# Kernel optimization log

Hardware: AMD Instinct MI355X
Metric: run time of the kernel (lower is better)

The kernel has to match this reference:

```python
"""Hybrid parallel-branch decoder trunk (2 layers), conditioned on a per-sequence vector.

Each layer (pre-RMSNorm, adaLN shift/scale/gate from c on every sub-layer):
  x = x + 1/2 * (1+g1) * SwiGLU(mod1(RMSNorm(x)))                      # macaron half-step FFN #1
  h = mod2(RMSNorm(x)); one combined projection h @ w_in -> columns for
      [RG-LRU x | RG-LRU gelu gate | stick-breaking qkv | FoX qkv | FoX forget logits | 3 merge gates]
      A: causal depthwise conv(4) -> RG-LRU scan, times gelu gate      (1024 ch, 16 blocks)
      B: stick-breaking attention, strictly causal, no softmax / no PE (8 heads x 64)
      C: forgetting attention (softmax + cumulative log-forget bias)    (8 heads x 64)
      each branch projected to D_MODEL, merged by per-channel sigmoid gates, then w_o
  x = x + (1+g2) * mixer_out
  x = x + 1/2 * (1+g3) * SwiGLU(mod3(RMSNorm(x)))                      # macaron half-step FFN #2
Final: RMSNorm with adaLN shift/scale from c.
Inputs: x (BATCH, SEQ, D_MODEL) f32, c (BATCH, D_MODEL) f32, per-layer weights stacked on a leading DEPTH axis.
Output: (BATCH, SEQ, D_MODEL).
"""
import jax, jax.numpy as jnp
from jax import lax
import numpy as np

D_MODEL = 1024
BATCH = 16
SEQ = 2048
DEPTH = 2

RG_WIDTH = 1024
RG_BLOCKS = 16
RG_BLOCK_DIM = RG_WIDTH // RG_BLOCKS
CONV_WIDTH = 4
RG_C = 8.0
SB_HEADS = 8
SB_HEAD_DIM = 64
SB_WIDTH = SB_HEADS * SB_HEAD_DIM
FOX_HEADS = 8
FOX_HEAD_DIM = 64
FOX_WIDTH = FOX_HEADS * FOX_HEAD_DIM
N_BRANCHES = 3
D_FF = 2816
Q_BLOCK = 128
N_SUBLAYERS = 3
EPS = 1e-6
IN_SIZES = (RG_WIDTH, RG_WIDTH, 3 * SB_WIDTH, 3 * FOX_WIDTH, FOX_HEADS, N_BRANCHES * D_MODEL)
N_IN = sum(IN_SIZES)


def _rmsnorm(x, gain):
    x32 = x.astype(jnp.float32)
    y = x32 * lax.rsqrt(jnp.mean(x32 * x32, axis=-1, keepdims=True) + EPS)
    return y.astype(x.dtype) * gain


def _modulate(h, shift, scale):
    return h * (1.0 + scale[:, None, :]) + shift[:, None, :]


def _swiglu(h, w1, w3, w2):
    return (jax.nn.silu(h @ w1) * (h @ w3)) @ w2


def _causal_depthwise_conv(x, w, b):
    y = lax.conv_general_dilated(
        x, w[:, None, :].astype(x.dtype), window_strides=(1,), padding=[(CONV_WIDTH - 1, 0)],
        dimension_numbers=('NWC', 'WIO', 'NWC'), feature_group_count=x.shape[-1])
    return y + b


def _block_diag(x, w, b):
    bsz, slen, _ = x.shape
    xb = x.reshape(bsz, slen, RG_BLOCKS, RG_BLOCK_DIM)
    return jnp.einsum('bsnd,nde->bsne', xb, w).reshape(bsz, slen, RG_WIDTH) + b


def _rg_lru(x, w_a, b_a, w_x, b_x, lam):
    x32 = x.astype(jnp.float32)
    r = jax.nn.sigmoid(_block_diag(x, w_a, b_a).astype(jnp.float32))
    i = jax.nn.sigmoid(_block_diag(x, w_x, b_x).astype(jnp.float32))
    log_a = -RG_C * r * jax.nn.softplus(-lam.astype(jnp.float32))
    a = jnp.exp(log_a)
    u = jnp.sqrt(-jnp.expm1(2.0 * log_a)) * (i * x32)

    def combine(left, right):
        a_l, b_l = left
        a_r, b_r = right
        return a_l * a_r, a_r * b_l + b_r

    _, h = lax.associative_scan(combine, (a, u), axis=1)
    return h.astype(x.dtype)


def _split_qkv(t, n_heads, head_dim):
    bsz, slen, _ = t.shape
    t = t.reshape(bsz, slen, 3, n_heads, head_dim).transpose(2, 0, 3, 1, 4)
    return t[0], t[1], t[2]


def _merge_heads(o):
    bsz, nh, slen, hd = o.shape
    return o.transpose(0, 2, 1, 3).reshape(bsz, slen, nh * hd)


def _stick_breaking_attention(q, k, v):
    slen, hd = q.shape[2], q.shape[3]
    scale = hd ** -0.5
    outs = []
    for blk in range(slen // Q_BLOCK):
        q0, q1 = blk * Q_BLOCK, (blk + 1) * Q_BLOCK
        z = jnp.einsum('bhqd,bhkd->bhqk', q[:, :, q0:q1], k[:, :, :q1],
                       preferred_element_type=jnp.float32) * scale
        t_idx = q0 + jnp.arange(Q_BLOCK)[:, None]
        s_idx = jnp.arange(q1)[None, :]
        strict = s_idx < t_idx
        log_keep = jnp.where(strict, jax.nn.log_sigmoid(-z), 0.0)
        suffix = lax.cumsum(log_keep, axis=3, reverse=True) - log_keep
        w = jnp.where(strict, jnp.exp(jax.nn.log_sigmoid(z) + suffix), 0.0)
        outs.append(jnp.einsum('bhqk,bhkd->bhqd', w.astype(v.dtype), v[:, :, :q1]))
    return jnp.concatenate(outs, axis=2)


def _forgetting_attention(q, k, v, log_f):
    slen, hd = q.shape[2], q.shape[3]
    scale = hd ** -0.5
    cum = lax.cumsum(log_f, axis=2)
    outs = []
    for blk in range(slen // Q_BLOCK):
        q0, q1 = blk * Q_BLOCK, (blk + 1) * Q_BLOCK
        z = jnp.einsum('bhqd,bhkd->bhqk', q[:, :, q0:q1], k[:, :, :q1],
                       preferred_element_type=jnp.float32) * scale
        z = z + cum[:, :, q0:q1, None] - cum[:, :, None, :q1]
        causal = jnp.arange(q1)[None, :] <= (q0 + jnp.arange(Q_BLOCK)[:, None])
        p = jax.nn.softmax(jnp.where(causal, z, -jnp.inf), axis=-1)
        outs.append(jnp.einsum('bhqk,bhkd->bhqd', p.astype(v.dtype), v[:, :, :q1]))
    return jnp.concatenate(outs, axis=2)


def _hybrid_mixer(h, w_in, conv_w, conv_b, rg_wa, rg_ba, rg_wx, rg_bx, rg_lam, fox_bf, merge_b,
                  w_rg, w_sb, w_fox, w_o):
    bsz, slen, _ = h.shape
    proj = h @ w_in
    cuts = np.cumsum(IN_SIZES)[:-1].tolist()
    rg_x, rg_gate, sb_qkv, fox_qkv, fox_f, merge = jnp.split(proj, cuts, axis=-1)
    xa = _causal_depthwise_conv(rg_x, conv_w, conv_b)
    ya = jax.nn.gelu(rg_gate) * _rg_lru(xa, rg_wa, rg_ba, rg_wx, rg_bx, rg_lam)
    q_b, k_b, v_b = _split_qkv(sb_qkv, SB_HEADS, SB_HEAD_DIM)
    yb = _merge_heads(_stick_breaking_attention(q_b, k_b, v_b))
    q_c, k_c, v_c = _split_qkv(fox_qkv, FOX_HEADS, FOX_HEAD_DIM)
    log_f = jax.nn.log_sigmoid((fox_f + fox_bf).astype(jnp.float32)).transpose(0, 2, 1)
    yc = _merge_heads(_forgetting_attention(q_c, k_c, v_c, log_f))
    g = jax.nn.sigmoid(merge + merge_b).reshape(bsz, slen, N_BRANCHES, D_MODEL)
    mixed = g[:, :, 0] * (ya @ w_rg) + g[:, :, 1] * (yb @ w_sb) + g[:, :, 2] * (yc @ w_fox)
    return mixed @ w_o


def setup_inputs(seed: int = 0) -> dict:
    key = jax.random.key(seed)
    ks = jax.random.split(key, 32)
    f32 = jnp.float32
    L, D = DEPTH, D_MODEL

    def nrm(k, shape, fan_in, mult=1.0):
        return jax.random.normal(k, shape, f32) * (mult * fan_in ** -0.5)

    def gain(k, shape):
        return 1.0 + 0.01 * jax.random.normal(k, shape, f32)

    def small(k, shape):
        return 0.01 * jax.random.normal(k, shape, f32)

    a_c = jax.random.uniform(ks[12], (L, RG_WIDTH), f32, 0.9, 0.999)
    a = a_c ** (1.0 / RG_C)
    rg_lam = jnp.log(a) - jnp.log1p(-a)
    return {
        "x": jax.random.normal(ks[0], (BATCH, SEQ, D), f32),
        "c": jax.random.normal(ks[1], (BATCH, D), f32),
        "ffn1_norm": gain(ks[2], (L, D)),
        "ffn1_w1": nrm(ks[3], (L, D, D_FF), D),
        "ffn1_w3": nrm(ks[4], (L, D, D_FF), D),
        "ffn1_w2": nrm(ks[5], (L, D_FF, D), D_FF),
        "mix_norm": gain(ks[6], (L, D)),
        "w_in": nrm(ks[7], (L, D, N_IN), D),
        "conv_w": nrm(ks[8], (L, CONV_WIDTH, RG_WIDTH), CONV_WIDTH),
        "conv_b": small(ks[9], (L, RG_WIDTH)),
        "rg_wa": nrm(ks[10], (L, RG_BLOCKS, RG_BLOCK_DIM, RG_BLOCK_DIM), RG_BLOCK_DIM),
        "rg_ba": small(ks[11], (L, RG_WIDTH)),
        "rg_wx": nrm(ks[13], (L, RG_BLOCKS, RG_BLOCK_DIM, RG_BLOCK_DIM), RG_BLOCK_DIM),
        "rg_bx": small(ks[14], (L, RG_WIDTH)),
        "rg_lam": rg_lam,
        "fox_bf": jax.random.uniform(ks[15], (L, FOX_HEADS), f32, 2.0, 5.0),
        "merge_b": small(ks[16], (L, N_BRANCHES * D)),
        "w_rg": nrm(ks[17], (L, RG_WIDTH, D), RG_WIDTH),
        "w_sb": nrm(ks[18], (L, SB_WIDTH, D), SB_WIDTH),
        "w_fox": nrm(ks[19], (L, FOX_WIDTH, D), FOX_WIDTH),
        "w_o": nrm(ks[20], (L, D, D), D),
        "ffn2_norm": gain(ks[21], (L, D)),
        "ffn2_w1": nrm(ks[22], (L, D, D_FF), D),
        "ffn2_w3": nrm(ks[23], (L, D, D_FF), D),
        "ffn2_w2": nrm(ks[24], (L, D_FF, D), D_FF),
        "ada_w": nrm(ks[25], (L, D, N_SUBLAYERS * 3 * D), D, 0.1),
        "ada_b": small(ks[26], (L, N_SUBLAYERS * 3 * D)),
        "final_norm": gain(ks[27], (D,)),
        "final_ada_w": nrm(ks[28], (D, 2 * D), D, 0.1),
        "final_ada_b": small(ks[29], (2 * D,)),
    }


def reference(x, c, ffn1_norm, ffn1_w1, ffn1_w3, ffn1_w2, mix_norm, w_in, conv_w, conv_b,
              rg_wa, rg_ba, rg_wx, rg_bx, rg_lam, fox_bf, merge_b, w_rg, w_sb, w_fox, w_o,
              ffn2_norm, ffn2_w1, ffn2_w3, ffn2_w2, ada_w, ada_b, final_norm, final_ada_w,
              final_ada_b):
    bsz = x.shape[0]
    c_act = jax.nn.silu(c)
    for l in range(DEPTH):
        mod = (c_act @ ada_w[l] + ada_b[l]).reshape(bsz, N_SUBLAYERS, 3, D_MODEL)
        h = _modulate(_rmsnorm(x, ffn1_norm[l]), mod[:, 0, 0], mod[:, 0, 1])
        x = x + 0.5 * (1.0 + mod[:, 0, 2])[:, None, :] * _swiglu(h, ffn1_w1[l], ffn1_w3[l], ffn1_w2[l])
        h = _modulate(_rmsnorm(x, mix_norm[l]), mod[:, 1, 0], mod[:, 1, 1])
        y = _hybrid_mixer(h, w_in[l], conv_w[l], conv_b[l], rg_wa[l], rg_ba[l], rg_wx[l], rg_bx[l],
                          rg_lam[l], fox_bf[l], merge_b[l], w_rg[l], w_sb[l], w_fox[l], w_o[l])
        x = x + (1.0 + mod[:, 1, 2])[:, None, :] * y
        h = _modulate(_rmsnorm(x, ffn2_norm[l]), mod[:, 2, 0], mod[:, 2, 1])
        x = x + 0.5 * (1.0 + mod[:, 2, 2])[:, None, :] * _swiglu(h, ffn2_w1[l], ffn2_w3[l], ffn2_w2[l])
    fm = (c_act @ final_ada_w + final_ada_b).reshape(bsz, 2, D_MODEL)
    return _modulate(_rmsnorm(x, final_norm), fm[:, 0], fm[:, 1])
```

## Files before the change

### kernel.hip

```cpp
#include <hip/hip_runtime.h>
#include <hip/hip_cooperative_groups.h>
#include <cstdio>
#include <cstdint>
namespace cg = cooperative_groups;
#ifndef SKIPM
#define SKIPM 0
#endif
#define RUN(bit) (fwd != 0 || !((SKIPM) >> (bit) & 1))
#ifndef REPM
#define REPM 0
#endif
#define REP(bit) (((REPM) >> (bit)) & 1)

#define LAS __attribute__((address_space(3)))
#define DI __device__ __forceinline__
typedef unsigned short bf16_t;
typedef short bf16x8 __attribute__((ext_vector_type(8)));
typedef short s16x4 __attribute__((ext_vector_type(4)));
typedef float f32x4 __attribute__((ext_vector_type(4)));
typedef float f32x16 __attribute__((ext_vector_type(16)));
typedef unsigned u32x4 __attribute__((ext_vector_type(4)));
typedef unsigned u32x2 __attribute__((ext_vector_type(2)));

constexpr int NB = 16, SEQ = 2048, DM = 1024, DFF = 2816, M = NB * SEQ, PP = 5120  , NADA = 9216;
// ... 3 lines not shown
constexpr float C2 = 0.125f * LOG2E;
constexpr size_t MiB = 1u << 20;
constexpr size_t WS_MOD = 1 * MiB;
constexpr size_t WS_FM = WS_MOD + (size_t)2 * NB * NADA * 4;
constexpr size_t WS_LOGF = 3 * MiB;
constexpr size_t WS_GSCR = 4 * MiB;
constexpr size_t WS_WUP1 = 36 * MiB;
constexpr size_t WS_WDN1 = 47 * MiB;
constexpr size_t WS_WUP2 = 53 * MiB;
constexpr size_t WS_WDN2 = 64 * MiB;
constexpr size_t WS_WIN = 70 * MiB;
constexpr size_t WS_WG = 80 * MiB;
constexpr size_t WS_WM = 86 * MiB;
constexpr size_t WS_WO = 90 * MiB;
constexpr size_t WS_XB = 92 * MiB;
constexpr size_t WS_DLAST = 332 * MiB;
constexpr size_t WS_PROJ = 156 * MiB;
constexpr size_t WS_HID = 156 * MiB;
constexpr size_t WS_END = 476 * MiB;
constexpr int LDS_BYTES = 147456;

struct Params { const float* in[30]; float* out; unsigned char* ws; };
typedef const __attribute__((address_space(4))) Params* KP;
__device__ __forceinline__ KP kparams() { KP q = (KP)__builtin_amdgcn_kernarg_segment_ptr(); asm volatile("" : "+s"(q)); return q; }

DI unsigned cvtpk(float lo, float hi) { typedef float f2 __attribute__((ext_vector_type(2))); typedef __bf16 b2 __attribute__((ext_vector_type(2))); f2 v = {lo, hi}; b2 b = __builtin_convertvector(v, b2); return __builtin_bit_cast(unsigned, b); }
DI float bf_lo(unsigned w) { return __uint_as_float(w << 16); }
DI float bf_hi(unsigned w) { return __uint_as_float(w & 0xffff0000u); }
DI float bf1(bf16_t v) { return __uint_as_float(((unsigned)v) << 16); }
DI bf16_t f2bf(float f) { return (bf16_t)(cvtpk(f, 0.f) & 0xffffu); }
DI float fexp2(float x) { return __builtin_amdgcn_exp2f(x); }
DI float flog2(float x) { return __builtin_amdgcn_logf(x); }
DI float frcp(float x) { return __builtin_amdgcn_rcpf(x); }
DI float sigmoidf(float v) { return frcp(1.f + fexp2(-v * LOG2E)); }
DI int opaque_tid() { int t = threadIdx.x; asm volatile("" : "+v"(t)); return t; }
DI float wave_sum(float v) {
#pragma unroll
    for (int o = 1; o < 64; o <<= 1) v += __shfl_xor(v, o);
    return v;
}
#define MFMA32(a, b, c) __builtin_amdgcn_mfma_f32_32x32x16_bf16((a), (b), (c), 0, 0, 0)
#define MFMA16(a, b, c) __builtin_amdgcn_mfma_f32_16x16x32_bf16((a), (b), (c), 0, 0, 0)

namespace pg8 {
constexpr int BM = 256, BK = 64, HALF = 128, HTB = HALF * BK * 2, STAGE_BYTES = 8 * HTB, NXCD = 8, WGM = 8;
DI int lds_byte(int r, int c) { const int st = (r >> 4) * 2 + (c >> 5), rr = r & 15, cc = c & 31, ob = rr * 64 + cc * 2; return st * 1024 + (ob ^ (((ob >> 9) & 1) << 5)); }
DI void stage_rc(int b, int& R, int& C) { const int st = b / 1024, sb = b % 1024, swz = sb ^ (((sb >> 9) & 1) << 5); R = (st >> 1) * 16 + swz / 64; C = (st & 1) * 32 + (swz % 64) / 2; }
DI int perm32(int rho) { const int n = rho >> 4, i = rho & 15; return 8 * (i >> 2) + 4 * n + (i & 3); }

enum { MODE_SWIGLU = 0, MODE_RESID = 1, MODE_PROJ = 2, MODE_GATE = 3, MODE_BRANCH = 4 };
struct Unit { const char* A; const char* B; unsigned lda, ldb; int nt, mode, pm, pn, aux; };
struct EpiCtx { bf16_t* hid; bf16_t* proj; bf16_t* hbuf; const float* mod; const float* merge_b; bf16_t* gscr; int dry; };

DI void tile_of(int L, int nM, int nN, int& pm, int& pn) {
    const int nwg = nM * nN; int wgid = L;
    { const int q = nwg / NXCD, r = nwg % NXCD, xcd = wgid % NXCD, off = wgid / NXCD; wgid = (xcd < r ? xcd * (q + 1) : r * (q + 1) + (xcd - r) * q) + off; }
    const int nig = WGM * nN, gid = wgid / nig, fm = gid * WGM, gsz = (nM - fm) < WGM ? (nM - fm) : WGM;
    pm = fm + ((wgid % nig) % gsz); pn = (wgid % nig) / gsz;
}

struct Sched {
    int kind, G, c, sub;
    const char *A0, *B0, *A1, *B1;
    DI bool next(int i, Unit& u) const {
        if (kind == 0) { const long L = (long)i * G + c; if (L >= 128 * 22) return false; tile_of((int)L, 128, 22, u.pm, u.pn);
            u.lda = 2048u; u.ldb = 2048u; u.A = A0 + (size_t)u.pm * 256 * 2048; u.B = B0 + (size_t)u.pn * 256 * 2048; u.nt = 16; u.mode = MODE_SWIGLU; u.aux = 0; return true; }
        if (kind == 1) { const long L = (long)i * G + c; if (L >= 128 * 4) return false; tile_of((int)L, 128, 4, u.pm, u.pn);
            u.lda = 5632u; u.ldb = 5632u; u.A = A0 + (size_t)u.pm * 256 * 5632; u.B = B0 + (size_t)u.pn * 256 * 5632; u.nt = 44; u.mode = MODE_RESID; u.aux = sub; return true; }
        if (kind == 2) { const long L = (long)i * G + c; if (L >= 128 * 20) return false; tile_of((int)L, 128, 20, u.pm, u.pn);
            u.lda = 2048u; u.ldb = 2048u; u.A = A0 + (size_t)u.pm * 256 * 2048; u.B = B0 + (size_t)u.pn * 256 * 2048; u.nt = 16; u.mode = MODE_PROJ; u.aux = 0; return true; }
        if (kind == 3) { if (i != 0) return false; tile_of(c, 128, 4, u.pm, u.pn); const int j = sub; u.aux = j;
            u.lda = 2048u; u.ldb = 2048u; u.A = A0 + (size_t)u.pm * 256 * 2048; u.B = B0 + (size_t)(j * 1024 + u.pn * 256) * 2048; u.nt = 16; u.mode = MODE_GATE; return true; }
        if (kind == 5) { if (i != 0) return false; tile_of(c, 128, 4, u.pm, u.pn); const int j = sub; u.aux = j;
            const int acol = (j == 0) ? 1024 : (j == 1 ? 2048 : 3584), kcol = (j == 0) ? 0 : (j == 1 ? 1024 : 1536);
            u.lda = PP * 2u; u.ldb = 4096u; u.A = A0 + (size_t)u.pm * 256 * (PP * 2) + acol * 2; u.B = B0 + (size_t)u.pn * 256 * 4096 + kcol * 2; u.nt = (j == 0) ? 16 : 8; u.mode = MODE_BRANCH; return true; }
        { const long L = (long)i * G + c; if (L >= 128 * 4) return false; tile_of((int)L, 128, 4, u.pm, u.pn);
            u.lda = PP * 2u; u.ldb = 2048u; u.A = A0 + (size_t)u.pm * 256 * (PP * 2); u.B = B0 + (size_t)u.pn * 256 * 2048; u.nt = 16; u.mode = MODE_RESID; u.aux = 1; return true; }
    }
};

DI void epilogue(const f32x4 (&acc)[2][2][4][2], const Unit& u, const EpiCtx& E, int tid, int wr, int wc, int fr, int fq) {
    const int row0 = u.pm * BM + wr * 64 + fr, colw = wc * 32 + 8 * fq;
    if (u.mode == MODE_SWIGLU) {
#pragma unroll
        for (int ai = 0; ai < 2; ++ai)
#pragma unroll
            for (int m = 0; m < 4; ++m) {
                bf16_t* rowp = E.hid + (size_t)(row0 + ai * HALF + m * 16) * DFF + u.pn * 128 + colw;
                float o[8];
#pragma unroll
                for (int n = 0; n < 2; ++n)
#pragma unroll
                    for (int e = 0; e < 4; ++e) { const float a = acc[ai][0][m][n][e], g = acc[ai][1][m][n][e]; o[4 * n + e] = a * sigmoidf(a) * g; }
                u32x4 w; w.x = cvtpk(o[0], o[1]); w.y = cvtpk(o[2], o[3]); w.z = cvtpk(o[4], o[5]); w.w = cvtpk(o[6], o[7]);
                *(u32x4*)rowp = w;
            }
    } else if (u.mode == MODE_RESID) {
#pragma unroll
        for (int ai = 0; ai < 2; ++ai)
#pragma unroll
            for (int m = 0; m < 4; ++m) {
                bf16_t* rowp = E.hbuf + (size_t)(row0 + ai * HALF + m * 16) * DM + u.pn * BM + colw;
#pragma unroll
                for (int bj = 0; bj < 2; ++bj) { const f32x4 v0 = acc[ai][bj][m][0], v1 = acc[ai][bj][m][1];
                    u32x4 w; w.x = cvtpk(v0[0], v0[1]); w.y = cvtpk(v0[2], v0[3]); w.z = cvtpk(v1[0], v1[1]); w.w = cvtpk(v1[2], v1[3]);
                    *(u32x4*)(rowp + bj * HALF) = w; }
            }
    } else if (u.mode == MODE_PROJ) {
        const float sc = (u.pn == 8 || u.pn == 9 || u.pn == 14 || u.pn == 15) ? C2 : 1.0f;
#pragma unroll
        for (int ai = 0; ai < 2; ++ai)
#pragma unroll
            for (int m = 0; m < 4; ++m) {
                bf16_t* rowp = E.proj + (size_t)(row0 + ai * HALF + m * 16) * PP + u.pn * BM + colw;
#pragma unroll
                for (int bj = 0; bj < 2; ++bj) { const f32x4 v0 = acc[ai][bj][m][0] * sc, v1 = acc[ai][bj][m][1] * sc;
                    u32x4 w; w.x = cvtpk(v0[0], v0[1]); w.y = cvtpk(v0[2], v0[3]); w.z = cvtpk(v1[0], v1[1]); w.w = cvtpk(v1[2], v1[3]);
                    *(u32x4*)(rowp + bj * HALF) = w; }
            }
    } else if (u.mode == MODE_GATE) {
        const float* bp = E.merge_b + u.aux * 1024 + u.pn * BM + colw;
        f32x4 bv[2][2];
#pragma unroll
        for (int bj = 0; bj < 2; ++bj)
#pragma unroll
            for (int n = 0; n < 2; ++n) bv[bj][n] = *(const f32x4*)(bp + bj * HALF + 4 * n);
#pragma unroll
        for (int ai = 0; ai < 2; ++ai)
#pragma unroll
            for (int m = 0; m < 4; ++m)
#pragma unroll
                for (int bj = 0; bj < 2; ++bj) { float o[8];
#pragma unroll
                    for (int n = 0; n < 2; ++n)
#pragma unroll
                        for (int e = 0; e < 4; ++e) o[4 * n + e] = sigmoidf(acc[ai][bj][m][n][e] + bv[bj][n][e]);
                    u32x4 w; w.x = cvtpk(o[0], o[1]); w.y = cvtpk(o[2], o[3]); w.z = cvtpk(o[4], o[5]); w.w = cvtpk(o[6], o[7]);
                    *(u32x4*)(E.gscr + ((size_t)(((ai * 4 + m) * 2 + bj) * NTHR) + tid) * 8) = w; }
    } else {
        const float dm = (E.dry && u.aux != 0) ? 0.0f : 1.0f;
#pragma unroll
        for (int ai = 0; ai < 2; ++ai)
#pragma unroll
            for (int m = 0; m < 4; ++m) {
                bf16_t* rowp = E.proj + (size_t)(row0 + ai * HALF + m * 16) * PP + u.pn * BM + colw;
#pragma unroll
                for (int bj = 0; bj < 2; ++bj) {
                    const u32x4 g = *(const u32x4*)(E.gscr + ((size_t)(((ai * 4 + m) * 2 + bj) * NTHR) + tid) * 8);
                    float o[8];
                    o[0] = dm * bf_lo(g.x) * acc[ai][bj][m][0][0]; o[1] = dm * bf_hi(g.x) * acc[ai][bj][m][0][1]; o[2] = dm * bf_lo(g.y) * acc[ai][bj][m][0][2]; o[3] = dm * bf_hi(g.y) * acc[ai][bj][m][0][3];
                    o[4] = dm * bf_lo(g.z) * acc[ai][bj][m][1][0]; o[5] = dm * bf_hi(g.z) * acc[ai][bj][m][1][1]; o[6] = dm * bf_lo(g.w) * acc[ai][bj][m][1][2]; o[7] = dm * bf_hi(g.w) * acc[ai][bj][m][1][3];
                    if (u.aux != 0) { const u32x4 q = *(const u32x4*)(rowp + bj * HALF);
                        o[0] += bf_lo(q.x); o[1] += bf_hi(q.x); o[2] += bf_lo(q.y); o[3] += bf_hi(q.y); o[4] += bf_lo(q.z); o[5] += bf_hi(q.z); o[6] += bf_lo(q.w); o[7] += bf_hi(q.w); }
                    u32x4 w; w.x = cvtpk(o[0], o[1]); w.y = cvtpk(o[2], o[3]); w.z = cvtpk(o[4], o[5]); w.w = cvtpk(o[6], o[7]);
                    *(u32x4*)(rowp + bj * HALF) = w; }
                if (m & 1) asm volatile("" ::: "memory");
            }
    }
}

DI void gemm_phase(LAS unsigned char* lds, const Sched& S, const EpiCtx& E) {
    const int tid = opaque_tid(), wid = __builtin_amdgcn_readfirstlane(tid >> 6), lane = tid & 63, wr = wid >> 2, wc = wid & 3, fr = lane & 15, fq = lane >> 4;
    int R0, C0; stage_rc(tid * 16, R0, C0);
    const int Rb0 = (R0 & ~31) + perm32(R0 & 31);
    const size_t kstep = (size_t)(BK * 2);
    const unsigned ldsw = (unsigned)wid * 1024u;
    const int aoff = lds_byte(wr * 64 + fr, fq * 8), boff = lds_byte(wc * 32 + fr, fq * 8);
#define PG8_SA(b, h) (((b) * 2 + (h)) * HTB)
#define PG8_SB(b, h) ((4 + (b) * 2 + (h)) * HTB)
#define PG8_STAGE(bufoff, gbase, v0, ld) do { \
        __builtin_amdgcn_global_load_lds((const unsigned*)((const char*)(gbase) + (v0)), (LAS unsigned*)(lds + (bufoff) + ldsw), 16, 0, 0); \
        __builtin_amdgcn_global_load_lds((const unsigned*)((const char*)(gbase) + (size_t)(ld) * 64 + (v0)), (LAS unsigned*)(lds + (bufoff) + ldsw + 8192), 16, 0, 0); } while (0)
#define PG8_LDA(dst, b, h) do { _Pragma("unroll") for (int m = 0; m < 4; ++m) _Pragma("unroll") for (int k = 0; k < 2; ++k) dst[m][k] = *(const LAS bf16x8*)(lds + PG8_SA(b, h) + aoff + m * 2048 + k * 1024); } while (0)
#define PG8_LDB(dst, b, h) do { _Pragma("unroll") for (int n = 0; n < 2; ++n) _Pragma("unroll") for (int k = 0; k < 2; ++k) dst[n][k] = *(const LAS bf16x8*)(lds + PG8_SB(b, h) + boff + n * 2048 + k * 1024); } while (0)
#define PG8_MMA(ai, bj, At, Bt) do { __builtin_amdgcn_s_setprio(1); _Pragma("unroll") for (int m = 0; m < 4; ++m) _Pragma("unroll") for (int n = 0; n < 2; ++n) _Pragma("unroll") for (int k = 0; k < 2; ++k) \
        acc[ai][bj][m][n] = __builtin_amdgcn_mfma_f32_16x16x32_bf16(Bt[n][k], At[m][k], acc[ai][bj][m][n], 0, 0, 0); __builtin_amdgcn_s_setprio(0); } while (0)
#define PG8_WAIT_V(n) asm volatile("s_waitcnt vmcnt(" #n ")" ::: "memory")
#define PG8_WAIT_L(n) asm volatile("s_waitcnt lgkmcnt(" #n ")" ::: "memory")
#define PG8_BAR __builtin_amdgcn_s_barrier()
#define PG8_SCHED __builtin_amdgcn_sched_barrier(0)
    Unit cur, nxt; int ui = 0;
    if (!S.next(0, cur)) return;
    f32x4 acc[2][2][4][2];
#pragma unroll
    for (int a = 0; a < 2; ++a)
#pragma unroll
        for (int b = 0; b < 2; ++b)
#pragma unroll
            for (int m = 0; m < 4; ++m)
#pragma unroll
                for (int n = 0; n < 2; ++n) acc[a][b][m][n] = (f32x4){0.f, 0.f, 0.f, 0.f};
    bf16x8 At[4][2], B0[2][2], B1[2][2];
    const char* cA = cur.A; const char* cB = cur.B;
    unsigned vA0 = (unsigned)R0 * cur.lda + (unsigned)C0 * 2u, vB0 = (unsigned)Rb0 * cur.ldb + (unsigned)C0 * 2u;
    unsigned lA = cur.lda, lB = cur.ldb;
    size_t hA = (size_t)HALF * cur.lda, hB = (size_t)HALF * cur.ldb;
    PG8_STAGE(PG8_SB(0, 0), cB, vB0, lB); PG8_STAGE(PG8_SB(0, 1), cB + hB, vB0, lB); PG8_STAGE(PG8_SA(0, 0), cA, vA0, lA); PG8_STAGE(PG8_SA(0, 1), cA + hA, vA0, lA);
    if (wr == 1) PG8_BAR;
    PG8_WAIT_V(2); PG8_BAR;
    PG8_STAGE(PG8_SB(1, 0), cB + kstep, vB0, lB); PG8_STAGE(PG8_SA(1, 0), cA + kstep, vA0, lA); PG8_STAGE(PG8_SB(1, 1), cB + hB + kstep, vB0, lB);
    PG8_WAIT_V(6); PG8_BAR;
    for (;;) {
        const bool has_next = S.next(ui + 1, nxt);
        const char* nA = has_next ? nxt.A : cA; const char* nB = has_next ? nxt.B : cB;
        const unsigned nlda = has_next ? nxt.lda : cur.lda, nldb = has_next ? nxt.ldb : cur.ldb;
        const unsigned nvA0 = (unsigned)R0 * nlda + (unsigned)C0 * 2u, nvB0 = (unsigned)Rb0 * nldb + (unsigned)C0 * 2u;
        const size_t nhA = (size_t)HALF * nlda, nhB = (size_t)HALF * nldb;
        const int nt = cur.nt;
        for (int t = 0; t < nt; t += 2) {
// ... 468 lines not shown
                float rs = 0.f;
#pragma unroll
                for (int i = 0; i < 16; ++i) { p0[i] = fexp2(p0[i] - mrun); p1[i] = fexp2(p1[i] - mrun); rs += p0[i] + p1[i]; }
                lrun += rs;
            }
            const LAS unsigned char* vb = Vb + (4 * hi + ((lane & 15) >> 2)) * 144 + (16 * ((lane >> 4) & 1) + 4 * (lane & 3)) * 2;
#pragma unroll
            for (int pq = 0; pq < 2; ++pq)
#pragma unroll
                for (int ss = 0; ss < 2; ++ss) {
                    u32x4 pw;
                    if (pq == 0) { pw.x = cvtpk(p0[8 * ss], p0[8 * ss + 1]); pw.y = cvtpk(p0[8 * ss + 2], p0[8 * ss + 3]); pw.z = cvtpk(p0[8 * ss + 4], p0[8 * ss + 5]); pw.w = cvtpk(p0[8 * ss + 6], p0[8 * ss + 7]); }
                    else { pw.x = cvtpk(p1[8 * ss], p1[8 * ss + 1]); pw.y = cvtpk(p1[8 * ss + 2], p1[8 * ss + 3]); pw.z = cvtpk(p1[8 * ss + 4], p1[8 * ss + 5]); pw.w = cvtpk(p1[8 * ss + 6], p1[8 * ss + 7]); }
                    const bf16x8 xs = __builtin_bit_cast(bf16x8, pw);
                    const LAS unsigned char* vr = vb + (32 * pq + 16 * ss) * 144;
                    const s16x4 l0 = vtr(vr), h0 = vtr(vr + 8 * 144), l1 = vtr(vr + 64), h1 = vtr(vr + 8 * 144 + 64);
                    const bf16x8 pa0 = __builtin_shufflevector(l0, h0, 0, 1, 2, 3, 4, 5, 6, 7), pa1 = __builtin_shufflevector(l1, h1, 0, 1, 2, 3, 4, 5, 6, 7);
                    y0 = MFMA32(pa0, xs, y0); y1 = MFMA32(pa1, xs, y1);
                }
        }
        if (more) { *(LAS u32x4*)(lds + AT_K + (buf ^ 1) * 9216 + soff) = kreg; *(LAS u32x4*)(lds + AT_V + (buf ^ 1) * 9216 + soff) = vreg; }
        if (SB) {
            const bool sat = __all(carry > 160.0f);
            if (lane == 0) xflag[buf * 8 + wid] = sat ? 1u : 0u;
        }
        __syncthreads();
        if (SB) {
            unsigned allsat = 1u;
#pragma unroll
            for (int w = 0; w < 8; ++w) allsat &= xflag[buf * 8 + w];
            if (allsat) break;
        }
    }
    float inv = 1.f;
    if (!SB) { const float lt = lrun + __shfl_xor(lrun, 32); inv = 1.0f / lt; }
    bf16_t* op = proj + (rowbase + qrow) * PP + colQ + 4 * hi;
#pragma unroll
    for (int g = 0; g < 4; ++g) {
        u32x2 w0, w1;
        w0.x = cvtpk(y0[4 * g] * inv, y0[4 * g + 1] * inv); w0.y = cvtpk(y0[4 * g + 2] * inv, y0[4 * g + 3] * inv);
        w1.x = cvtpk(y1[4 * g] * inv, y1[4 * g + 1] * inv); w1.y = cvtpk(y1[4 * g + 2] * inv, y1[4 * g + 3] * inv);
        if (!dry) { *(u32x2*)(op + 8 * g) = w0; *(u32x2*)(op + 32 + 8 * g) = w1; }
    }
}


#define XB_TMO      128
#define XB_XCNT(j)  (256  + 64 * (j))
#define XB_XSUB(j)  (1280 + 64 * (j))
#define XB_XGEN(j)  (2304 + 64 * (j))
#define XB_TOP      3328
#define XB_TOPGEN   3392
#define XCD_BAR_WORDS 3456
#define XB_SPIN_CAP (1u << 18)
DI unsigned xb_ld(unsigned* p)              { return __hip_atomic_load(p, __ATOMIC_RELAXED, __HIP_MEMORY_SCOPE_AGENT); }
DI unsigned xb_add(unsigned* p, unsigned v) { return __hip_atomic_fetch_add(p, v, __ATOMIC_RELAXED, __HIP_MEMORY_SCOPE_AGENT); }
DI unsigned xb_xcc_id() { return (unsigned)__builtin_amdgcn_s_getreg((3 << 11) | 20) & 0xFu; }
#define XB_SPIN(cond, bar) do { unsigned _sp = 0; while (cond) { __builtin_amdgcn_s_sleep(1); \
    if ((++_sp & 255u) == 0u) { if (xb_ld(&(bar)[XB_TMO])) break; if (_sp > XB_SPIN_CAP) { atomicAdd(&(bar)[XB_TMO], 1u); break; } } } } while (0)
struct XcdBarrier { unsigned* bar; unsigned x; volatile LAS unsigned* st; };
DI XcdBarrier xcd_barrier_post(unsigned* bar, volatile LAS unsigned* st) {
    XcdBarrier b; b.bar = bar; b.x = xb_xcc_id(); b.st = st;
    if (threadIdx.x == 0) (void)xb_add(&bar[XB_XCNT(b.x)], 1u);
    return b;
}
DI void xcd_barrier_complete(unsigned* bar, unsigned x, unsigned& nloc, unsigned& nx) {
    const unsigned G = gridDim.x * gridDim.y * gridDim.z;
    unsigned sum, cnt, mine, sp = 0u;
    for (;;) {
        sum = 0u; cnt = 0u; mine = 0u;
#pragma unroll
        for (unsigned j = 0; j < 16; ++j) { const unsigned c = xb_ld(&bar[XB_XCNT(j)]); sum += c; cnt += (c > 0u) ? 1u : 0u; mine = (j == x) ? c : mine; }
        if (sum == G) break;
        __builtin_amdgcn_s_sleep(1);
        if ((++sp & 255u) == 0u) { if (xb_ld(&bar[XB_TMO])) break; if (sp > XB_SPIN_CAP) { atomicAdd(&bar[XB_TMO], 1u); break; } }
    }
    nloc = mine > 0u ? mine : 1u; nx = cnt > 0u ? cnt : 1u;
}
DI void xcd_barrier(const XcdBarrier& b) {
    asm volatile("s_waitcnt vmcnt(0)" ::: "memory");
    __syncthreads();
    if (threadIdx.x == 0) {
        unsigned* bar = b.bar;
        __builtin_amdgcn_s_waitcnt(0);
        unsigned nloc = b.st[0], nx = b.st[1];
        if (nloc == 0u) { xcd_barrier_complete(bar, b.x, nloc, nx); b.st[0] = nloc; b.st[1] = nx; }
        const unsigned old = xb_add(&bar[XB_XSUB(b.x)], 1u);
        const unsigned gen = old / nloc;
        if (old + 1u == (gen + 1u) * nloc) {
            __builtin_amdgcn_fence(__ATOMIC_RELEASE, "agent");
            asm volatile("s_waitcnt vmcnt(0)" ::: "memory");
            const unsigned og = xb_add(&bar[XB_TOP], 1u);
            const unsigned tg = og / nx;
            if (og + 1u == (tg + 1u) * nx) xb_add(&bar[XB_TOPGEN], 1u);
            else XB_SPIN(xb_ld(&bar[XB_TOPGEN]) == tg, bar);
            __builtin_amdgcn_fence(__ATOMIC_ACQUIRE, "agent");
            xb_add(&bar[XB_XGEN(b.x)], 1u);
            asm volatile("s_waitcnt vmcnt(0)" ::: "memory");
        } else {
            XB_SPIN(xb_ld(&bar[XB_XGEN(b.x)]) == gen, bar);
            __builtin_amdgcn_fence(__ATOMIC_ACQUIRE, "agent");
            asm volatile("s_waitcnt vmcnt(0)" ::: "memory");
        }
    }
    __syncthreads();
}

template <int KIND>
DI void run_gemm(LAS unsigned char* lds, int l, int ffn, int c, int sub, int dry = 0) {
    const KP p = kparams();
    unsigned char* ws = p->ws;
    pg8::EpiCtx E; E.hid = (bf16_t*)(ws + WS_HID); E.proj = (bf16_t*)(ws + WS_PROJ); E.hbuf = (KIND == 1 && l == 1 && ffn == 1) ? (bf16_t*)(ws + WS_DLAST) : (bf16_t*)p->out;
    E.mod = (const float*)(ws + WS_MOD) + (size_t)l * NB * NADA; E.merge_b = p->in[16] + (size_t)l * 3072;
    E.gscr = (bf16_t*)(ws + WS_GSCR) + (size_t)blockIdx.x * 65536; E.dry = dry;
    pg8::Sched S; S.kind = KIND; S.G = gridDim.x; S.c = c; S.sub = sub; S.A1 = nullptr; S.B1 = nullptr;
    if (KIND == 0) { S.A0 = (const char*)p->out; S.B0 = (const char*)(ws + (ffn ? WS_WUP2 : WS_WUP1)); }
    else if (KIND == 1) { S.A0 = (const char*)(ws + WS_HID); S.B0 = (const char*)(ws + (ffn ? WS_WDN2 : WS_WDN1)); }
    else if (KIND == 2) { S.A0 = (const char*)p->out; S.B0 = (const char*)(ws + WS_WIN); }
    else if (KIND == 3) { S.A0 = (const char*)p->out; S.B0 = (const char*)(ws + WS_WG); }
    else if (KIND == 5) { S.A0 = (const char*)(ws + WS_PROJ); S.B0 = (const char*)(ws + WS_WM); }
    else { S.A0 = (const char*)(ws + WS_PROJ); S.B0 = (const char*)(ws + WS_WO); }
    pg8::gemm_phase(lds, S, E);
}

__global__ void __launch_bounds__(NTHR, 2) fwd_megakernel(Params p_unused) {
    extern __shared__ __attribute__((aligned(16))) unsigned char lds_raw[];
    LAS unsigned char* lds = (LAS unsigned char*)lds_raw;
    cg::grid_group grid = cg::this_grid();
    const int G = gridDim.x, bx = blockIdx.x;
    { const KP p = kparams(); unsigned* bw = (unsigned*)p->ws;
      if (bx == 0) for (int i = threadIdx.x; i < XCD_BAR_WORDS; i += NTHR) __hip_atomic_store(bw + i, 0u, __ATOMIC_RELAXED, __HIP_MEMORY_SCOPE_AGENT);
      if (threadIdx.x < 2) ((volatile LAS unsigned*)(lds + 131072))[threadIdx.x] = 0u; }
#define GW_ARGS (int)(bx * NWAVES + __builtin_amdgcn_readfirstlane(opaque_tid() >> 6)), G * NWAVES

#ifndef NFWD
#define NFWD 1
#endif
    XcdBarrier xbar; xbar.bar = nullptr; xbar.x = 0; xbar.st = nullptr;
    for (int fwd = 0; fwd < NFWD; ++fwd) {
    if (REP(0)) for (int u = bx; u < 160; u += G) ada_unit(u, lds);
    if (RUN(0)) for (int u = bx; u < 160; u += G) ada_unit(u, lds);
    if (REP(1)) convert_weights(0, lds, GW_ARGS);
    if (RUN(1)) convert_weights(0, lds, GW_ARGS);
    if (fwd == 0) { grid.sync(); xbar = xcd_barrier_post((unsigned*)kparams()->ws, (volatile LAS unsigned*)(lds + 131072)); }
    else { XcdBarrier b_ = xbar; b_.bar = (unsigned*)kparams()->ws; xcd_barrier(b_); }
#define SEAM() do { XcdBarrier b_ = xbar; b_.bar = (unsigned*)kparams()->ws; xcd_barrier(b_); if (REP(16)) xcd_barrier(b_); } while (0)

    for (int l = 0; l < 2; ++l) {
        if (REP(1)) if (l == 1) convert_weights(1, lds, GW_ARGS);
        if (REP(2)) if (l == 0) norm_phase(l, 1, 0, lds, GW_ARGS);
        if (RUN(1)) if (l == 1) convert_weights(1, lds, GW_ARGS);
        if (RUN(2)) { if (l == 0) norm_phase(l, 1, 0, lds, GW_ARGS); else norm_phase(l, 0, 0, lds, GW_ARGS, 2, 0); }
        SEAM();
        if (REP(3)) run_gemm<0>(lds, l, 0, bx, 0, 1);
        if (RUN(3)) run_gemm<0>(lds, l, 0, bx, 0);
        SEAM();
        if (REP(4)) run_gemm<1>(lds, l, 0, bx, 0, 1);
        if (RUN(4)) run_gemm<1>(lds, l, 0, bx, 0);
        SEAM();
        if (RUN(5)) norm_phase(l, 2, 1, lds, GW_ARGS, 0, l);
        SEAM();
        if (REP(6)) run_gemm<2>(lds, l, 0, bx, 0, 1);
        if (RUN(6)) run_gemm<2>(lds, l, 0, bx, 0);
        SEAM();
        if (REPM & 0x380) {
        for (int u = bx; u < 256 + 2048; u += G) {
            if (u < 256) { if (REP(7)) rg_unit(l, u >> 4, u & 15, lds, 1); }
            else { const int a = u - 256, lv = a >> 8, cc = a & 255, qb = 7 - lv, bh = cc >> 1; const int ty = (((0x99 >> qb) ^ cc) & 1) ? 0 : 1;
                if (ty == 0) { if (REP(8)) attn_unit<true>(bh >> 3, bh & 7, qb, lds, 1); } else { if (REP(9)) attn_unit<false>(bh >> 3, bh & 7, qb, lds, 1); } }
        }
        }
        for (int u = bx; u < 256 + 2048; u += G) {
            if (u < 256) { if (RUN(7)) rg_unit(l, u >> 4, u & 15, lds); }
            else { const int a = u - 256, lv = a >> 8, cc = a & 255, qb = 7 - lv, bh = cc >> 1;
                const int ty = (((0x99 >> qb) ^ cc) & 1) ? 0 : 1;
                if (ty == 0) { if (RUN(8)) attn_unit<true>(bh >> 3, bh & 7, qb, lds); } else { if (RUN(9)) attn_unit<false>(bh >> 3, bh & 7, qb, lds); } }
        }
        SEAM();
        if (RUN(10)) {
            for (int L = bx; L < 512; L += G)
                for (int j = 0; j < 3; ++j) { if (REP(10)) { run_gemm<3>(lds, l, 0, L, j, 1); run_gemm<5>(lds, l, 0, L, j, 1); } run_gemm<3>(lds, l, 0, L, j); run_gemm<5>(lds, l, 0, L, j); }
        }
        SEAM();
        if (REP(11)) run_gemm<4>(lds, l, 0, bx, 1, 1);
        if (RUN(11)) run_gemm<4>(lds, l, 0, bx, 1);
        SEAM();
        if (RUN(12)) norm_phase(l, 0, 2, lds, GW_ARGS, 1, l);
        SEAM();
        if (REP(13)) run_gemm<0>(lds, l, 1, bx, 0, 1);
        if (RUN(13)) run_gemm<0>(lds, l, 1, bx, 0);
        SEAM();
        if (REP(14)) run_gemm<1>(lds, l, 1, bx, 2, 1);
        if (RUN(14)) run_gemm<1>(lds, l, 1, bx, 2);
        SEAM();
    }
    if (RUN(15)) norm_phase(0, 3, 0, lds, GW_ARGS, 2, 1);
    if (fwd + 1 < NFWD) SEAM();
    }
}

extern "C" void kernel_launch(void* const* d_in, const int* in_sizes, int n_in, void* d_out, int out_size, void* d_ws, size_t ws_size, hipStream_t stream) {
    static int grid = 0;
    if (grid == 0) {
        if (n_in != 30 || out_size != M * DM || ws_size < WS_END) { fprintf(stderr, "kernel_launch: unexpected shapes (n_in %d out %d ws %zu)\n", n_in, out_size, ws_size); grid = -1; return; }
        int dev = 0, cus = 0, per_cu = 0;
        (void)hipGetDevice(&dev);
        (void)hipDeviceGetAttribute(&cus, hipDeviceAttributeMultiprocessorCount, dev);
        if (hipFuncSetAttribute((const void*)fwd_megakernel, hipFuncAttributeMaxDynamicSharedMemorySize, LDS_BYTES) != hipSuccess) { fprintf(stderr, "kernel_launch: hipFuncSetAttribute failed\n"); grid = -1; return; }
        if (hipOccupancyMaxActiveBlocksPerMultiprocessor(&per_cu, (const void*)fwd_megakernel, NTHR, LDS_BYTES) != hipSuccess || per_cu < 1) per_cu = 1;
        (void)hipGetLastError();
        grid = cus >= 256 ? 256 : cus;
        (void)per_cu;
    }
    if (grid < 0) return;
    Params p{};
    for (int i = 0; i < 30; ++i) p.in[i] = (const float*)d_in[i];
    p.out = (float*)d_out; p.ws = (unsigned char*)d_ws;
    void* args[] = {&p};
    hipError_t e = hipLaunchCooperativeKernel((const void*)fwd_megakernel, dim3(grid), dim3(NTHR), args, LDS_BYTES, stream);
    if (e != hipSuccess) fprintf(stderr, "cooperative launch failed: %s (grid %d)\n", hipGetErrorString(e), grid);
}
```

Baseline: 4.796 ms.

## Partition work per XCD and replace global seams with XCD-local barriers

When the grid has exactly 256 blocks spread 32 per XCD over 8 XCDs, each block gets a virtual rank inside its XCD. Every GEMM, norm and mixer phase then works only on that XCD's slice of 16 row-tiles (2048 tokens, one batch slice), so the phases can be separated by a 32-block XCD-local barrier instead of a grid-wide one. This removes cross-XCD synchronisation latency and keeps data within one XCD's L2. The cost is a runtime check with a fallback to the old global path, and barriers that only stay correct as long as no phase reads rows owned by another XCD. The change also drops the REP/dry-run debug paths and adds an unconditional compiler memory fence in the epilogue loop.

```diff
diff --git a/kernel.hip b/kernel.hip
--- a/kernel.hip
+++ b/kernel.hip
@@ -79,6 +79,10 @@
 struct Unit { const char* A; const char* B; unsigned lda, ldb; int nt, mode, pm, pn, aux; };
 struct EpiCtx { bf16_t* hid; bf16_t* proj; bf16_t* hbuf; const float* mod; const float* merge_b; bf16_t* gscr; int dry; };
 
+DI void tile_loc(int L, int nM, int nN, int& pm, int& pn) {
+    const int nig = WGM * nN, gid = L / nig, fm = gid * WGM, gsz = (nM - fm) < WGM ? (nM - fm) : WGM;
+    pm = fm + ((L % nig) % gsz); pn = (L % nig) / gsz;
+}
 DI void tile_of(int L, int nM, int nN, int& pm, int& pn) {
     const int nwg = nM * nN; int wgid = L;
     { const int q = nwg / NXCD, r = nwg % NXCD, xcd = wgid % NXCD, off = wgid / NXCD; wgid = (xcd < r ? xcd * (q + 1) : r * (q + 1) + (xcd - r) * q) + off; }
@@ -87,21 +91,21 @@
 }
 
 struct Sched {
-    int kind, G, c, sub;
+    int kind, G, c, sub, nM, pmoff;
     const char *A0, *B0, *A1, *B1;
     DI bool next(int i, Unit& u) const {
-        if (kind == 0) { const long L = (long)i * G + c; if (L >= 128 * 22) return false; tile_of((int)L, 128, 22, u.pm, u.pn);
+        if (kind == 0) { const long L = (long)i * G + c; if (L >= nM * 22) return false; if (nM == 128) tile_of((int)L, 128, 22, u.pm, u.pn); else { tile_loc((int)L, nM, 22, u.pm, u.pn); u.pm += pmoff; }
             u.lda = 2048u; u.ldb = 2048u; u.A = A0 + (size_t)u.pm * 256 * 2048; u.B = B0 + (size_t)u.pn * 256 * 2048; u.nt = 16; u.mode = MODE_SWIGLU; u.aux = 0; return true; }
-        if (kind == 1) { const long L = (long)i * G + c; if (L >= 128 * 4) return false; tile_of((int)L, 128, 4, u.pm, u.pn);
+        if (kind == 1) { const long L = (long)i * G + c; if (L >= nM * 4) return false; if (nM == 128) tile_of((int)L, 128, 4, u.pm, u.pn); else { tile_loc((int)L, nM, 4, u.pm, u.pn); u.pm += pmoff; }
             u.lda = 5632u; u.ldb = 5632u; u.A = A0 + (size_t)u.pm * 256 * 5632; u.B = B0 + (size_t)u.pn * 256 * 5632; u.nt = 44; u.mode = MODE_RESID; u.aux = sub; return true; }
-        if (kind == 2) { const long L = (long)i * G + c; if (L >= 128 * 20) return false; tile_of((int)L, 128, 20, u.pm, u.pn);
+        if (kind == 2) { const long L = (long)i * G + c; if (L >= nM * 20) return false; if (nM == 128) tile_of((int)L, 128, 20, u.pm, u.pn); else { tile_loc((int)L, nM, 20, u.pm, u.pn); u.pm += pmoff; }
             u.lda = 2048u; u.ldb = 2048u; u.A = A0 + (size_t)u.pm * 256 * 2048; u.B = B0 + (size_t)u.pn * 256 * 2048; u.nt = 16; u.mode = MODE_PROJ; u.aux = 0; return true; }
-        if (kind == 3) { if (i != 0) return false; tile_of(c, 128, 4, u.pm, u.pn); const int j = sub; u.aux = j;
+        if (kind == 3) { if (i != 0) return false; if (nM == 128) tile_of(c, 128, 4, u.pm, u.pn); else { tile_loc(c, nM, 4, u.pm, u.pn); u.pm += pmoff; } const int j = sub; u.aux = j;
             u.lda = 2048u; u.ldb = 2048u; u.A = A0 + (size_t)u.pm * 256 * 2048; u.B = B0 + (size_t)(j * 1024 + u.pn * 256) * 2048; u.nt = 16; u.mode = MODE_GATE; return true; }
-        if (kind == 5) { if (i != 0) return false; tile_of(c, 128, 4, u.pm, u.pn); const int j = sub; u.aux = j;
+        if (kind == 5) { if (i != 0) return false; if (nM == 128) tile_of(c, 128, 4, u.pm, u.pn); else { tile_loc(c, nM, 4, u.pm, u.pn); u.pm += pmoff; } const int j = sub; u.aux = j;
             const int acol = (j == 0) ? 1024 : (j == 1 ? 2048 : 3584), kcol = (j == 0) ? 0 : (j == 1 ? 1024 : 1536);
             u.lda = PP * 2u; u.ldb = 4096u; u.A = A0 + (size_t)u.pm * 256 * (PP * 2) + acol * 2; u.B = B0 + (size_t)u.pn * 256 * 4096 + kcol * 2; u.nt = (j == 0) ? 16 : 8; u.mode = MODE_BRANCH; return true; }
-        { const long L = (long)i * G + c; if (L >= 128 * 4) return false; tile_of((int)L, 128, 4, u.pm, u.pn);
+        { const long L = (long)i * G + c; if (L >= nM * 4) return false; if (nM == 128) tile_of((int)L, 128, 4, u.pm, u.pn); else { tile_loc((int)L, nM, 4, u.pm, u.pn); u.pm += pmoff; }
             u.lda = PP * 2u; u.ldb = 2048u; u.A = A0 + (size_t)u.pm * 256 * (PP * 2); u.B = B0 + (size_t)u.pn * 256 * 2048; u.nt = 16; u.mode = MODE_RESID; u.aux = 1; return true; }
     }
 };
@@ -181,7 +185,7 @@
                         o[0] += bf_lo(q.x); o[1] += bf_hi(q.x); o[2] += bf_lo(q.y); o[3] += bf_hi(q.y); o[4] += bf_lo(q.z); o[5] += bf_hi(q.z); o[6] += bf_lo(q.w); o[7] += bf_hi(q.w); }
                     u32x4 w; w.x = cvtpk(o[0], o[1]); w.y = cvtpk(o[2], o[3]); w.z = cvtpk(o[4], o[5]); w.w = cvtpk(o[6], o[7]);
                     *(u32x4*)(rowp + bj * HALF) = w; }
-                if (m & 1) asm volatile("" ::: "memory");
+                asm volatile("" ::: "memory");
             }
     }
 }
@@ -756,6 +760,9 @@
 #define XB_TOP      3328
 #define XB_TOPGEN   3392
 #define XCD_BAR_WORDS 3456
+#define XL_SUB(j)   (3456 + 64 * (j))
+#define XL_GEN(j)   (4480 + 64 * (j))
+#define BAR_WORDS_ALL 5504
 #define XB_SPIN_CAP (1u << 18)
 DI unsigned xb_ld(unsigned* p)              { return __hip_atomic_load(p, __ATOMIC_RELAXED, __HIP_MEMORY_SCOPE_AGENT); }
 DI unsigned xb_add(unsigned* p, unsigned v) { return __hip_atomic_fetch_add(p, v, __ATOMIC_RELAXED, __HIP_MEMORY_SCOPE_AGENT); }
@@ -765,7 +772,7 @@
 struct XcdBarrier { unsigned* bar; unsigned x; volatile LAS unsigned* st; };
 DI XcdBarrier xcd_barrier_post(unsigned* bar, volatile LAS unsigned* st) {
     XcdBarrier b; b.bar = bar; b.x = xb_xcc_id(); b.st = st;
-    if (threadIdx.x == 0) (void)xb_add(&bar[XB_XCNT(b.x)], 1u);
+    if (threadIdx.x == 0) st[2] = xb_add(&bar[XB_XCNT(b.x)], 1u);
     return b;
 }
 DI void xcd_barrier_complete(unsigned* bar, unsigned x, unsigned& nloc, unsigned& nx) {
@@ -780,6 +787,23 @@
         if ((++sp & 255u) == 0u) { if (xb_ld(&bar[XB_TMO])) break; if (sp > XB_SPIN_CAP) { atomicAdd(&bar[XB_TMO], 1u); break; } }
     }
     nloc = mine > 0u ? mine : 1u; nx = cnt > 0u ? cnt : 1u;
+}
+DI void xcd_local_barrier(unsigned* bar, unsigned x) {
+    asm volatile("s_waitcnt vmcnt(0)" ::: "memory");
+    __syncthreads();
+    if (threadIdx.x == 0) {
+        __builtin_amdgcn_s_waitcnt(0);
+        const unsigned old = xb_add(&bar[XL_SUB(x)], 1u);
+        const unsigned gen = old / 32u;
+        if (old + 1u == (gen + 1u) * 32u) {
+            __builtin_amdgcn_fence(__ATOMIC_RELEASE, "agent");
+            asm volatile("s_waitcnt vmcnt(0)" ::: "memory");
+            xb_add(&bar[XL_GEN(x)], 1u);
+        } else XB_SPIN(xb_ld(&bar[XL_GEN(x)]) == gen, bar);
+        __builtin_amdgcn_fence(__ATOMIC_ACQUIRE, "agent");
+        asm volatile("s_waitcnt vmcnt(0)" ::: "memory");
+    }
+    __syncthreads();
 }
 DI void xcd_barrier(const XcdBarrier& b) {
     asm volatile("s_waitcnt vmcnt(0)" ::: "memory");
@@ -811,13 +835,13 @@
 }
 
 template <int KIND>
-DI void run_gemm(LAS unsigned char* lds, int l, int ffn, int c, int sub, int dry = 0) {
+DI void run_gemm(LAS unsigned char* lds, int l, int ffn, int c, int sub, int dry = 0, int xcc = -1) {
     const KP p = kparams();
     unsigned char* ws = p->ws;
     pg8::EpiCtx E; E.hid = (bf16_t*)(ws + WS_HID); E.proj = (bf16_t*)(ws + WS_PROJ); E.hbuf = (KIND == 1 && l == 1 && ffn == 1) ? (bf16_t*)(ws + WS_DLAST) : (bf16_t*)p->out;
     E.mod = (const float*)(ws + WS_MOD) + (size_t)l * NB * NADA; E.merge_b = p->in[16] + (size_t)l * 3072;
     E.gscr = (bf16_t*)(ws + WS_GSCR) + (size_t)blockIdx.x * 65536; E.dry = dry;
-    pg8::Sched S; S.kind = KIND; S.G = gridDim.x; S.c = c; S.sub = sub; S.A1 = nullptr; S.B1 = nullptr;
+    pg8::Sched S; S.kind = KIND; S.G = (xcc >= 0) ? 32 : (int)gridDim.x; S.c = c; S.sub = sub; S.A1 = nullptr; S.B1 = nullptr; S.nM = (xcc >= 0) ? 16 : 128; S.pmoff = (xcc >= 0) ? 16 * xcc : 0;
     if (KIND == 0) { S.A0 = (const char*)p->out; S.B0 = (const char*)(ws + (ffn ? WS_WUP2 : WS_WUP1)); }
     else if (KIND == 1) { S.A0 = (const char*)(ws + WS_HID); S.B0 = (const char*)(ws + (ffn ? WS_WDN2 : WS_WDN1)); }
     else if (KIND == 2) { S.A0 = (const char*)p->out; S.B0 = (const char*)(ws + WS_WIN); }
@@ -833,73 +857,67 @@
     cg::grid_group grid = cg::this_grid();
     const int G = gridDim.x, bx = blockIdx.x;
     { const KP p = kparams(); unsigned* bw = (unsigned*)p->ws;
-      if (bx == 0) for (int i = threadIdx.x; i < XCD_BAR_WORDS; i += NTHR) __hip_atomic_store(bw + i, 0u, __ATOMIC_RELAXED, __HIP_MEMORY_SCOPE_AGENT);
-      if (threadIdx.x < 2) ((volatile LAS unsigned*)(lds + 131072))[threadIdx.x] = 0u; }
-#define GW_ARGS (int)(bx * NWAVES + __builtin_amdgcn_readfirstlane(opaque_tid() >> 6)), G * NWAVES
+      if (bx == 0) for (int i = threadIdx.x; i < BAR_WORDS_ALL; i += NTHR) __hip_atomic_store(bw + i, 0u, __ATOMIC_RELAXED, __HIP_MEMORY_SCOPE_AGENT);
+      if (threadIdx.x < 4) ((volatile LAS unsigned*)(lds + 131072))[threadIdx.x] = 0u; }
+    int vb = bx, xl = 0, xcc = -1, rk = 0;
+#define GW_ARGS (int)(vb * NWAVES + __builtin_amdgcn_readfirstlane(opaque_tid() >> 6)), G * NWAVES
 
 #ifndef NFWD
 #define NFWD 1
 #endif
     XcdBarrier xbar; xbar.bar = nullptr; xbar.x = 0; xbar.st = nullptr;
     for (int fwd = 0; fwd < NFWD; ++fwd) {
-    if (REP(0)) for (int u = bx; u < 160; u += G) ada_unit(u, lds);
-    if (RUN(0)) for (int u = bx; u < 160; u += G) ada_unit(u, lds);
-    if (REP(1)) convert_weights(0, lds, GW_ARGS);
+    if (RUN(0)) for (int u = vb; u < 160; u += G) ada_unit(u, lds);
     if (RUN(1)) convert_weights(0, lds, GW_ARGS);
     if (fwd == 0) { grid.sync(); xbar = xcd_barrier_post((unsigned*)kparams()->ws, (volatile LAS unsigned*)(lds + 131072)); }
     else { XcdBarrier b_ = xbar; b_.bar = (unsigned*)kparams()->ws; xcd_barrier(b_); }
-#define SEAM() do { XcdBarrier b_ = xbar; b_.bar = (unsigned*)kparams()->ws; xcd_barrier(b_); if (REP(16)) xcd_barrier(b_); } while (0)
+#define SEAM_G() do { XcdBarrier b_ = xbar; b_.bar = (unsigned*)kparams()->ws; xcd_barrier(b_); } while (0)
+#define SEAM_L() do { if (xl) xcd_local_barrier((unsigned*)kparams()->ws, (unsigned)xcc); else SEAM_G(); } while (0)
+#define LOC (xl ? xcc : -1)
 
     for (int l = 0; l < 2; ++l) {
-        if (REP(1)) if (l == 1) convert_weights(1, lds, GW_ARGS);
-        if (REP(2)) if (l == 0) norm_phase(l, 1, 0, lds, GW_ARGS);
         if (RUN(1)) if (l == 1) convert_weights(1, lds, GW_ARGS);
         if (RUN(2)) { if (l == 0) norm_phase(l, 1, 0, lds, GW_ARGS); else norm_phase(l, 0, 0, lds, GW_ARGS, 2, 0); }
-        SEAM();
-        if (REP(3)) run_gemm<0>(lds, l, 0, bx, 0, 1);
-        if (RUN(3)) run_gemm<0>(lds, l, 0, bx, 0);
-        SEAM();
-        if (REP(4)) run_gemm<1>(lds, l, 0, bx, 0, 1);
-        if (RUN(4)) run_gemm<1>(lds, l, 0, bx, 0);
-        SEAM();
+        SEAM_G();
+        if (l == 0 && fwd == 0 && G == 256) {
+            unsigned* bw = (unsigned*)kparams()->ws; bool ok = true;
+#pragma unroll
+            for (int j = 0; j < 16; ++j) { const unsigned cnt = xb_ld(&bw[XB_XCNT(j)]); ok = ok && (cnt == (j < 8 ? 32u : 0u)); }
+            const unsigned r_ = ((volatile LAS unsigned*)(lds + 131072))[2];
+            if (ok && r_ < 32u && xbar.x < 8u) { xl = 1; xcc = (int)xbar.x; rk = (int)r_; vb = xcc * 32 + rk; }
+        }
+        const int gc = xl ? rk : bx;
+        if (RUN(3)) run_gemm<0>(lds, l, 0, gc, 0, 0, LOC);
+        SEAM_L();
+        if (RUN(4)) run_gemm<1>(lds, l, 0, gc, 0, 0, LOC);
+        SEAM_L();
         if (RUN(5)) norm_phase(l, 2, 1, lds, GW_ARGS, 0, l);
-        SEAM();
-        if (REP(6)) run_gemm<2>(lds, l, 0, bx, 0, 1);
-        if (RUN(6)) run_gemm<2>(lds, l, 0, bx, 0);
-        SEAM();
-        if (REPM & 0x380) {
-        for (int u = bx; u < 256 + 2048; u += G) {
-            if (u < 256) { if (REP(7)) rg_unit(l, u >> 4, u & 15, lds, 1); }
-            else { const int a = u - 256, lv = a >> 8, cc = a & 255, qb = 7 - lv, bh = cc >> 1; const int ty = (((0x99 >> qb) ^ cc) & 1) ? 0 : 1;
-                if (ty == 0) { if (REP(8)) attn_unit<true>(bh >> 3, bh & 7, qb, lds, 1); } else { if (REP(9)) attn_unit<false>(bh >> 3, bh & 7, qb, lds, 1); } }
-        }
-        }
-        for (int u = bx; u < 256 + 2048; u += G) {
+        SEAM_L();
+        if (RUN(6)) run_gemm<2>(lds, l, 0, gc, 0, 0, LOC);
+        SEAM_L();
+        for (int u = vb; u < 256 + 2048; u += G) {
             if (u < 256) { if (RUN(7)) rg_unit(l, u >> 4, u & 15, lds); }
             else { const int a = u - 256, lv = a >> 8, cc = a & 255, qb = 7 - lv, bh = cc >> 1;
                 const int ty = (((0x99 >> qb) ^ cc) & 1) ? 0 : 1;
                 if (ty == 0) { if (RUN(8)) attn_unit<true>(bh >> 3, bh & 7, qb, lds); } else { if (RUN(9)) attn_unit<false>(bh >> 3, bh & 7, qb, lds); } }
         }
-        SEAM();
+        SEAM_L();
         if (RUN(10)) {
-            for (int L = bx; L < 512; L += G)
-                for (int j = 0; j < 3; ++j) { if (REP(10)) { run_gemm<3>(lds, l, 0, L, j, 1); run_gemm<5>(lds, l, 0, L, j, 1); } run_gemm<3>(lds, l, 0, L, j); run_gemm<5>(lds, l, 0, L, j); }
-        }
-        SEAM();
-        if (REP(11)) run_gemm<4>(lds, l, 0, bx, 1, 1);
-        if (RUN(11)) run_gemm<4>(lds, l, 0, bx, 1);
-        SEAM();
+            if (xl) { for (int L = rk; L < 64; L += 32) for (int j = 0; j < 3; ++j) { run_gemm<3>(lds, l, 0, L, j, 0, xcc); run_gemm<5>(lds, l, 0, L, j, 0, xcc); } }
+            else { for (int L = bx; L < 512; L += G) for (int j = 0; j < 3; ++j) { run_gemm<3>(lds, l, 0, L, j); run_gemm<5>(lds, l, 0, L, j); } }
+        }
+        SEAM_L();
+        if (RUN(11)) run_gemm<4>(lds, l, 0, gc, 1, 0, LOC);
+        SEAM_L();
         if (RUN(12)) norm_phase(l, 0, 2, lds, GW_ARGS, 1, l);
-        SEAM();
-        if (REP(13)) run_gemm<0>(lds, l, 1, bx, 0, 1);
-        if (RUN(13)) run_gemm<0>(lds, l, 1, bx, 0);
-        SEAM();
-        if (REP(14)) run_gemm<1>(lds, l, 1, bx, 2, 1);
-        if (RUN(14)) run_gemm<1>(lds, l, 1, bx, 2);
-        SEAM();
+        SEAM_L();
+        if (RUN(13)) run_gemm<0>(lds, l, 1, gc, 0, 0, LOC);
+        SEAM_L();
+        if (RUN(14)) run_gemm<1>(lds, l, 1, gc, 2, 0, LOC);
+        if (l == 0) SEAM_G(); else SEAM_L();
     }
     if (RUN(15)) norm_phase(0, 3, 0, lds, GW_ARGS, 2, 1);
-    if (fwd + 1 < NFWD) SEAM();
+    if (fwd + 1 < NFWD) SEAM_G();
     }
 }
 
```

New measurement: 4.785 ms (median of 2 runs). About the same (-0.2%).
